# Performance work log

Measured on AMD Instinct MI355X. Metric: run time of the kernel, lower is better.

The kernel has to match this reference:

```python
import jax, jax.numpy as jnp
from jax import lax
import numpy as np


D_MODEL = 1024
BATCH = 8
SEQ = 4096
DEPTH = 1

GLA_HEADS = 4
GLA_DK = D_MODEL // (2 * GLA_HEADS)
GLA_DV = D_MODEL // GLA_HEADS
GLA_GATE_RANK = 16
GLA_GATE_NORM = 16.0
GLA_CHUNK = 64
MLA_HEADS = 8
MLA_Q_RANK = 3 * D_MODEL // 8
MLA_KV_RANK = D_MODEL // 4
MLA_NOPE = D_MODEL // 16
MLA_ROPE = D_MODEL // 32
MLA_V = D_MODEL // MLA_HEADS
MLA_QBLOCK = 128
ROPE_THETA = 10000.0
D_FF = 4 * D_MODEL
EPS = 1e-6
POS_OFFSET_MAX = 1024

GLA_QK_W = GLA_HEADS * GLA_DK
GLA_V_W = GLA_HEADS * GLA_DV
MLA_QK_HEAD = MLA_NOPE + MLA_ROPE
SPLITS = (GLA_QK_W, GLA_QK_W, GLA_V_W, GLA_V_W, GLA_GATE_RANK, GLA_GATE_RANK,
          MLA_Q_RANK, MLA_KV_RANK, MLA_ROPE, D_MODEL, D_MODEL)
D_IN = sum(SPLITS)
SPLIT_IDX = tuple(int(i) for i in np.cumsum(SPLITS)[:-1])


def rmsnorm(x, g):
    xf = x.astype(jnp.float32)
    y = xf * lax.rsqrt(jnp.mean(xf * xf, axis=-1, keepdims=True) + EPS)
    return (y * g.astype(jnp.float32)).astype(x.dtype)


def rope(x, positions):
    half = x.shape[-1] // 2
    inv = ROPE_THETA ** (-jnp.arange(half, dtype=jnp.float32) / half)
    ang = positions.astype(jnp.float32)[:, :, None] * inv
    cos = jnp.cos(ang)[:, :, None, :]
    sin = jnp.sin(ang)[:, :, None, :]
    xf = x.astype(jnp.float32)
    x1, x2 = xf[..., :half], xf[..., half:]
    return jnp.concatenate([x1 * cos - x2 * sin, x1 * sin + x2 * cos], axis=-1).astype(x.dtype)


def gla_direction(q, k, v, log_a, include_diag):
    B, S, H, DK = q.shape
    DV = v.shape[-1]
    C = GLA_CHUNK
    N = S // C

    def chunks(t):
        return t.astype(jnp.float32).reshape(B, N, C, H, t.shape[-1]).transpose(0, 3, 1, 2, 4)

    q, k, v, log_a = chunks(q), chunks(k), chunks(v), chunks(log_a)
    b = jnp.cumsum(log_a, axis=3)
    b_last = b[:, :, :, -1:, :]
    q_dec = q * jnp.exp(b)
    k_dec = k * jnp.exp(-b)
    k_end = k * jnp.exp(b_last - b)
    mask = jnp.tril(jnp.ones((C, C), dtype=bool), 0 if include_diag else -1)
    scores = jnp.where(mask, jnp.einsum('bhnck,bhnsk->bhncs', q_dec, k_dec), 0.0)
    o_intra = jnp.einsum('bhncs,bhnsv->bhncv', scores, v)

    def step(state, inp):
        qc, kc, vc, dc = inp
        o = jnp.einsum('bhck,bhkv->bhcv', qc, state)
        state = state * dc[..., None] + jnp.einsum('bhck,bhcv->bhkv', kc, vc)
        return state, o

    to_scan = lambda t: jnp.moveaxis(t, 2, 0)
    state0 = jnp.zeros((B, H, DK, DV), jnp.float32)
    _, o_inter = lax.scan(step, state0, (to_scan(q_dec), to_scan(k_end), to_scan(v),
                                         to_scan(jnp.exp(b_last[:, :, :, 0, :]))))
    o = o_intra + jnp.moveaxis(o_inter, 0, 2)
    return o.transpose(0, 2, 3, 1, 4).reshape(B, S, H, DV)


def gla_branch(gq, gk, gv, gr, z_gf, z_gb, w_gate_f, b_gate_f, w_gate_b, b_gate_b, g_gla):
    B, S, _ = gq.shape
    heads = lambda t, d: t.reshape(B, S, GLA_HEADS, d)
    q = heads(gq, GLA_DK) * (GLA_DK ** -0.5)
    k = heads(gk, GLA_DK)
    v = heads(gv, GLA_DV)
    la_f = jax.nn.log_sigmoid((z_gf @ w_gate_f + b_gate_f).astype(jnp.float32)) / GLA_GATE_NORM
    la_b = jax.nn.log_sigmoid((z_gb @ w_gate_b + b_gate_b).astype(jnp.float32)) / GLA_GATE_NORM
    flip = lambda t: t[:, ::-1]
    o_f = gla_direction(q, k, v, heads(la_f, GLA_DK), True)
    o_b = flip(gla_direction(flip(q), flip(k), flip(v), flip(heads(la_b, GLA_DK)), False))
    o = rmsnorm(o_f + o_b, g_gla.reshape(GLA_HEADS, GLA_DV))
    o = o.reshape(B, S, GLA_V_W) * jax.nn.silu(gr.astype(jnp.float32))
    return o.astype(gq.dtype)


def mla_branch(cq, ckv, kr, positions, g_q, w_uq, g_kv, w_ukv):
    B, S, _ = cq.shape
    H = MLA_HEADS
    q = (rmsnorm(cq, g_q) @ w_uq).reshape(B, S, H, MLA_QK_HEAD)
    q = jnp.concatenate([q[..., :MLA_NOPE], rope(q[..., MLA_NOPE:], positions)], axis=-1)
    q = q * (MLA_QK_HEAD ** -0.5)
    kv = (rmsnorm(ckv, g_kv) @ w_ukv).reshape(B, S, H, MLA_NOPE + MLA_V)
    k_nope, v = kv[..., :MLA_NOPE], kv[..., MLA_NOPE:]
    k_rope = rope(kr[:, :, None, :], positions)
    k = jnp.concatenate([k_nope, jnp.broadcast_to(k_rope, (B, S, H, MLA_ROPE))], axis=-1)
    nb = S // MLA_QBLOCK
    qb = q.reshape(B, nb, MLA_QBLOCK, H, MLA_QK_HEAD).transpose(1, 0, 3, 2, 4)
    kt = k.transpose(0, 2, 1, 3)
    vt = v.transpose(0, 2, 1, 3)

    def attend(qblk):
        s = jnp.einsum('bhqd,bhkd->bhqk', qblk, kt).astype(jnp.float32)
        p = jax.nn.softmax(s, axis=-1)
        return jnp.einsum('bhqk,bhkv->bhqv', p.astype(vt.dtype), vt)

    o = lax.map(attend, qb)
    return o.transpose(1, 0, 3, 2, 4).reshape(B, S, H * MLA_V)


def setup_inputs(seed: int = 0) -> dict:
    key = jax.random.key(seed)
    ks = jax.random.split(key, 24)
    f32 = jnp.float32
    L = DEPTH
    nrm = lambda k, shape, fan: jax.random.normal(k, shape, f32) * (fan ** -0.5)
    gain = lambda k, shape: 1.0 + 0.02 * jax.random.normal(k, shape, f32)
    x = jax.random.normal(ks[0], (BATCH, SEQ, D_MODEL), f32)
    positions = (jnp.arange(SEQ, dtype=jnp.int32)[None, :]
                 + jax.random.randint(ks[1], (BATCH, 1), 0, POS_OFFSET_MAX, dtype=jnp.int32))
    return {
        'x': x,
        'positions': positions,
        'g_mix': gain(ks[2], (L, D_MODEL)),
        'w_in': nrm(ks[3], (L, D_MODEL, D_IN), D_MODEL),
        'w_gate_f': nrm(ks[4], (L, GLA_GATE_RANK, GLA_QK_W), GLA_GATE_RANK),
        'b_gate_f': 0.1 * jax.random.normal(ks[5], (L, GLA_QK_W), f32),
        'w_gate_b': nrm(ks[6], (L, GLA_GATE_RANK, GLA_QK_W), GLA_GATE_RANK),
        'b_gate_b': 0.1 * jax.random.normal(ks[7], (L, GLA_QK_W), f32),
        'g_gla': gain(ks[8], (L, GLA_V_W)),
        'g_q': gain(ks[9], (L, MLA_Q_RANK)),
        'w_uq': nrm(ks[10], (L, MLA_Q_RANK, MLA_HEADS * MLA_QK_HEAD), MLA_Q_RANK),
        'g_kv': gain(ks[11], (L, MLA_KV_RANK)),
        'w_ukv': nrm(ks[12], (L, MLA_KV_RANK, MLA_HEADS * (MLA_NOPE + MLA_V)), MLA_KV_RANK),
        'w_out': nrm(ks[13], (L, D_MODEL, D_MODEL), D_MODEL),
        'g_mlp': gain(ks[14], (L, D_MODEL)),
        'w_ff1': nrm(ks[15], (L, D_MODEL, D_FF), D_MODEL),
        'w_ff2': nrm(ks[16], (L, D_FF, D_MODEL), D_FF),
        'g_final': gain(ks[17], (D_MODEL,)),
    }


def reference(x, positions, g_mix, w_in, w_gate_f, b_gate_f, w_gate_b, b_gate_b, g_gla,
              g_q, w_uq, g_kv, w_ukv, w_out, g_mlp, w_ff1, w_ff2, g_final):
    h = x
    for l in range(DEPTH):
        n = rmsnorm(h, g_mix[l])
        proj = n @ w_in[l]
        (gq, gk, gv, gr, z_gf, z_gb, cq, ckv, kr, z_ma, z_mb) = jnp.split(proj, SPLIT_IDX, axis=-1)
        y_gla = gla_branch(gq, gk, gv, gr, z_gf, z_gb, w_gate_f[l], b_gate_f[l],
                           w_gate_b[l], b_gate_b[l], g_gla[l])
        y_mla = mla_branch(cq, ckv, kr, positions, g_q[l], w_uq[l], g_kv[l], w_ukv[l])
        merged = jax.nn.sigmoid(z_ma) * y_gla + jax.nn.sigmoid(z_mb) * y_mla
        h = h + merged @ w_out[l]
        m = rmsnorm(h, g_mlp[l])
        h = h + jnp.square(jax.nn.relu(m @ w_ff1[l])) @ w_ff2[l]
    return rmsnorm(h, g_final)
```

## Files before the change

### kernel.hip

```cpp
#include <hip/hip_runtime.h>
#include <hip/hip_cooperative_groups.h>
#include <cstdio>
#include <cstdint>
namespace cg = cooperative_groups;

typedef unsigned short bf16_t;
typedef short bf16x8 __attribute__((ext_vector_type(8)));
typedef short s16x4 __attribute__((ext_vector_type(4)));
typedef float f32x2 __attribute__((ext_vector_type(2)));
typedef float f32x4 __attribute__((ext_vector_type(4)));
typedef float f32x8 __attribute__((ext_vector_type(8)));
typedef float f32x16 __attribute__((ext_vector_type(16)));
typedef unsigned u32x2 __attribute__((ext_vector_type(2)));
typedef unsigned u32x4 __attribute__((ext_vector_type(4)));
typedef _Float16 f16x8 __attribute__((ext_vector_type(8)));
#define DI __device__ __forceinline__
typedef __bf16 bf16x2_t __attribute__((ext_vector_type(2)));
DI unsigned cvt_pk_bf16(float lo, float hi) { f32x2 v = {lo, hi}; bf16x2_t b = __builtin_convertvector(v, bf16x2_t); return __builtin_bit_cast(unsigned, b); }
DI float bf2f(unsigned short b) { return __uint_as_float((unsigned)b << 16); }
DI float bflo(unsigned w) { return __uint_as_float(w << 16); }
DI float bfhi(unsigned w) { return __uint_as_float(w & 0xffff0000u); }
DI u32x4 pack8(const f32x4 a, const f32x4 b) { u32x4 w; w.x = cvt_pk_bf16(a[0], a[1]); w.y = cvt_pk_bf16(a[2], a[3]); w.z = cvt_pk_bf16(b[0], b[1]); w.w = cvt_pk_bf16(b[2], b[3]); return w; }
DI void unpack8(const u32x4 w, float* f) { f[0] = bflo(w.x); f[1] = bfhi(w.x); f[2] = bflo(w.y); f[3] = bfhi(w.y); f[4] = bflo(w.z); f[5] = bfhi(w.z); f[6] = bflo(w.w); f[7] = bfhi(w.w); }

// ... 292 lines not shown
                for (int bj = 0; bj < 2; ++bj) { const size_t off = (size_t)(row0 + ai * 128 + m * 16) * DM + colb + bj * 128;
                    pre[m][bj][0] = *(const f32x4*)(base + off); pre[m][bj][1] = *(const f32x4*)(base + off + 4); }
            asm volatile("" ::: "memory");
#pragma unroll
            for (int m = 0; m < 4; ++m) {
                const int row = row0 + ai * 128 + m * 16; float s = 0.f;
#pragma unroll
                for (int bj = 0; bj < 2; ++bj) {
                    const size_t off = (size_t)row * DM + colb + bj * 128;
                    const f32x4 v0 = pre[m][bj][0] + acc[ai][bj][m][0], v1 = pre[m][bj][1] + acc[ai][bj][m][1];
                    *(f32x4*)(out + off) = v0; *(f32x4*)(out + off + 4) = v1;
                    if (WRITE_HB) *(u32x4*)(hb + off) = pack8(v0, v1);
                    s += (v0[0] * v0[0] + v0[1] * v0[1]) + (v0[2] * v0[2] + v0[3] * v0[3]) + (v1[0] * v1[0] + v1[1] * v1[1]) + (v1[2] * v1[2] + v1[3] * v1[3]);
                }
                s += __shfl_xor(s, 16); s += __shfl_xor(s, 32);
                if (fq == 0) atomicAdd(ssq + row, s);
            }
            asm volatile("" ::: "memory");
        }
    }
};
template <bool BASE_BF16> struct EpiResB {
    static constexpr bool PERM = true, AFTER_DRAIN = false;
    const void* base; bf16_t* hb; float* ssq;
    DI void operator()(const f32x4 (&acc)[2][2][4][2], const Unit& u, int wr, int wc, int fr, int fq) const {
        const int row0 = u.pm * 256 + wr * 64 + fr; const int colb = u.pn * 256 + wc * 32 + 8 * fq;
#pragma unroll
        for (int ai = 0; ai < 2; ++ai) {
            f32x4 pre[4][2][2];
#pragma unroll
            for (int m = 0; m < 4; ++m)
#pragma unroll
                for (int bj = 0; bj < 2; ++bj) { const size_t off = (size_t)(row0 + ai * 128 + m * 16) * DM + colb + bj * 128;
                    if (BASE_BF16) { float f[8]; unpack8(*(const u32x4*)((const bf16_t*)base + off), f); pre[m][bj][0] = (f32x4){f[0], f[1], f[2], f[3]}; pre[m][bj][1] = (f32x4){f[4], f[5], f[6], f[7]}; }
                    else { pre[m][bj][0] = *(const f32x4*)((const float*)base + off); pre[m][bj][1] = *(const f32x4*)((const float*)base + off + 4); } }
            asm volatile("" ::: "memory");
#pragma unroll
            for (int m = 0; m < 4; ++m) {
                const int row = row0 + ai * 128 + m * 16; float s = 0.f;
#pragma unroll
                for (int bj = 0; bj < 2; ++bj) {
                    const size_t off = (size_t)row * DM + colb + bj * 128;
                    const f32x4 v0 = pre[m][bj][0] + acc[ai][bj][m][0], v1 = pre[m][bj][1] + acc[ai][bj][m][1];
                    *(u32x4*)(hb + off) = pack8(v0, v1);
                    s += (v0[0] * v0[0] + v0[1] * v0[1]) + (v0[2] * v0[2] + v0[3] * v0[3]) + (v1[0] * v1[0] + v1[1] * v1[1]) + (v1[2] * v1[2] + v1[3] * v1[3]);
                }
                if (ssq) { s += __shfl_xor(s, 16); s += __shfl_xor(s, 32);
                    if (fq == 0) atomicAdd(ssq + row, s); }
            }
            asm volatile("" ::: "memory");
        }
    }
};
struct EpiFF1 {
    static constexpr bool PERM = true, AFTER_DRAIN = false;
    bf16_t* ub; const float* ssq;
    DI void operator()(const f32x4 (&acc)[2][2][4][2], const Unit& u, int wr, int wc, int fr, int fq) const {
        const int row0 = u.pm * 256 + wr * 64 + fr;
#pragma unroll
        for (int ai = 0; ai < 2; ++ai)
#pragma unroll
            for (int m = 0; m < 4; ++m) {
                const int row = row0 + ai * 128 + m * 16;
                const float rs = rsqrtf(ssq[row] * (1.0f / 1024.0f) + EPS);
#pragma unroll
                for (int bj = 0; bj < 2; ++bj) {
                    f32x4 v0 = acc[ai][bj][m][0] * rs, v1 = acc[ai][bj][m][1] * rs;
#pragma unroll
                    for (int e = 0; e < 4; ++e) { const float a = fmaxf(v0[e], 0.f), b = fmaxf(v1[e], 0.f); v0[e] = a * a; v1[e] = b * b; }
                    { const int col = u.pn * 256 + bj * 128 + wc * 32 + 8 * fq;
                      *(u32x4*)(ub + (((size_t)(row >> 8) * (DFF / 64) + (col >> 6)) * 256 + (row & 255)) * 64 + (col & 63)) = pack8(v0, v1); }
                }
            }
    }
};

namespace att {
constexpr int QBLK = 32, KVBLK = 64, LDQ = 1024, LDKK = 768, LDKV = 1024;
#ifndef ATT_SDEPTH
#define ATT_SDEPTH 1
#endif
constexpr int SDEPTH = ATT_SDEPTH;
constexpr float THRL = 11.5f;
constexpr size_t SHM_V = KVBLK * 128 * 2, SHM_K = KVBLK * 256, SHM_ATTN = 3 * SHM_V + 3 * SHM_K + NWAVES * 64 * 4;
#define KSWZ(row, colB) ((row) * 256 + ((colB) ^ (((row) & 15) << 4)))
#define SBAR() __builtin_amdgcn_sched_barrier(0)
DI int crow(int r, int hi) { return (r & 3) + 8 * (r >> 2) + 4 * hi; }
DI void partialSM(f32x16& p0, f32x16& p1, float& m_reg, float& mn, float& alpha) {
  float pmax = p0[0];
#pragma unroll
  for (int r = 1; r < 16; ++r) pmax = fmaxf(pmax, p0[r]);
#pragma unroll
  for (int r = 0; r < 16; ++r) pmax = fmaxf(pmax, p1[r]);
  { auto rr = __builtin_amdgcn_permlane32_swap(__float_as_uint(pmax), __float_as_uint(pmax), false, false);
    pmax = fmaxf(__uint_as_float(rr[0]), __uint_as_float(rr[1])); }
  if (__builtin_expect(__all(pmax - m_reg <= THRL), 1)) { mn = m_reg; alpha = 1.f; }
  else { mn = fmaxf(m_reg, pmax); alpha = __builtin_amdgcn_exp2f(m_reg - mn); m_reg = mn; }
#pragma unroll
  for (int r = 0; r < 16; ++r) p0[r] = p0[r] - mn;
#pragma unroll
  for (int r = 0; r < 16; ++r) p1[r] = p1[r] - mn;
#pragma unroll
  for (int r = 0; r < 16; ++r) p0[r] = __builtin_amdgcn_exp2f(p0[r]);
}
DI void finishSM(f32x16& p0, f32x16& p1, float alpha, float& l_reg, bf16x8& pa0, bf16x8& pa1, bf16x8& pa2, bf16x8& pa3) {
#pragma unroll
  for (int r = 0; r < 16; ++r) p1[r] = __builtin_amdgcn_exp2f(p1[r]);
  float ps = 0;
#pragma unroll
  for (int r = 0; r < 16; ++r) ps += p0[r];
#pragma unroll
  for (int r = 0; r < 16; ++r) ps += p1[r];
  { auto rr = __builtin_amdgcn_permlane32_swap(__float_as_uint(ps), __float_as_uint(ps), false, false);
    ps = __uint_as_float(rr[0]) + __uint_as_float(rr[1]); }
  l_reg = l_reg * alpha + ps;
#define PK4(P, BASE, OUT) do { unsigned a0 = cvt_pk_bf16(P[BASE + 0], P[BASE + 1]), a1 = cvt_pk_bf16(P[BASE + 2], P[BASE + 3]);   \
    unsigned b0 = cvt_pk_bf16(P[BASE + 4], P[BASE + 5]), b1 = cvt_pk_bf16(P[BASE + 6], P[BASE + 7]);                              \
    auto r0 = __builtin_amdgcn_permlane32_swap(a0, b0, false, false); auto r1 = __builtin_amdgcn_permlane32_swap(a1, b1, false, false); \
    u32x4 w = {r0[0], r1[0], r0[1], r1[1]}; OUT = *reinterpret_cast<bf16x8*>(&w); } while (0)
  PK4(p0, 0, pa0); PK4(p0, 8, pa1); PK4(p1, 0, pa2); PK4(p1, 8, pa3);
#undef PK4
}
DI void qkt(f32x16& p0, f32x16& p1, const bf16_t* Ks, const bf16x8* qr, int r32, int hi) {
  p0 = f32x16{}; p1 = f32x16{};
#pragma unroll
  for (int d0 = 0; d0 < 6; ++d0) { const int cb = (d0 * 16 + hi * 8) * 2;
    bf16x8 b0 = *reinterpret_cast<const bf16x8*>((const char*)Ks + KSWZ(r32, cb));
    bf16x8 b1 = *reinterpret_cast<const bf16x8*>((const char*)Ks + KSWZ(32 + r32, cb));
    p0 = __builtin_amdgcn_mfma_f32_32x32x16_bf16(b0, qr[d0], p0, 0, 0, 0);
    p1 = __builtin_amdgcn_mfma_f32_32x32x16_bf16(b1, qr[d0], p1, 0, 0, 0); }
}
DI int v_st(int k, int c) { const int kk = (k & ~0xC) | ((k & 4) << 1) | ((k & 8) >> 1); return ((kk >> 3) * 4 + (c >> 5)) * 512 + ((kk & 7) * 32 + (c & 31)) * 2; }
DI int v_rd_base(int lane) { return ((lane & 3) << 3) | (((lane >> 2) & 3) << 6) | (((lane >> 4) & 1) << 5) | (((lane >> 5) & 1) << 8); }
constexpr int v_rd_off(int d0, int ks, int half) { return d0 * 512 + ks * 4096 + half * 2048; }
template <int OFF> DI s16x4 tr_read(int vb) {
  s16x4 r; asm volatile("ds_read_b64_tr_b16 %0, %1 offset:%2" : "=&v"(r) : "v"(vb), "i"(OFF) : "memory"); return r;
}
template <int D0> DI void pv_one(f32x16& od, int vb, bf16x8 pa0, bf16x8 pa1, bf16x8 pa2, bf16x8 pa3) {
  const s16x4 l0 = tr_read<v_rd_off(D0, 0, 0)>(vb), h0 = tr_read<v_rd_off(D0, 0, 1)>(vb), l1 = tr_read<v_rd_off(D0, 1, 0)>(vb), h1 = tr_read<v_rd_off(D0, 1, 1)>(vb);
  const s16x4 l2 = tr_read<v_rd_off(D0, 2, 0)>(vb), h2 = tr_read<v_rd_off(D0, 2, 1)>(vb), l3 = tr_read<v_rd_off(D0, 3, 0)>(vb), h3 = tr_read<v_rd_off(D0, 3, 1)>(vb);
  asm volatile("s_waitcnt lgkmcnt(0)" ::: "memory"); SBAR();
#define PK(L, H) (bf16x8){L[0], L[1], L[2], L[3], H[0], H[1], H[2], H[3]}
  od = __builtin_amdgcn_mfma_f32_32x32x16_bf16(pa0, PK(l0, h0), od, 0, 0, 0);
  od = __builtin_amdgcn_mfma_f32_32x32x16_bf16(pa1, PK(l1, h1), od, 0, 0, 0);
  od = __builtin_amdgcn_mfma_f32_32x32x16_bf16(pa2, PK(l2, h2), od, 0, 0, 0);
  od = __builtin_amdgcn_mfma_f32_32x32x16_bf16(pa3, PK(l3, h3), od, 0, 0, 0);
#undef PK
}
DI void pv_d0(f32x16* o, int vb, bf16x8 pa0, bf16x8 pa1, bf16x8 pa2, bf16x8 pa3) {
  pv_one<0>(o[0], vb, pa0, pa1, pa2, pa3); pv_one<1>(o[1], vb, pa0, pa1, pa2, pa3); pv_one<2>(o[2], vb, pa0, pa1, pa2, pa3); pv_one<3>(o[3], vb, pa0, pa1, pa2, pa3);
}
DI void attn_dense_body(const bf16_t* Qb, const bf16_t* __restrict__ Kh, const bf16_t* __restrict__ Vh, bf16_t* Ob, int seq, char* lds) {
  const int tid = threadIdx.x, wid = tid >> 6, lane = tid & 63, r32 = lane & 31, hi = lane >> 5;
  bf16_t* V_lds = (bf16_t*)lds; bf16_t* K_lds = (bf16_t*)(lds + 3 * SHM_V);
  float* ws = (float*)(lds + 3 * SHM_V + 3 * SHM_K) + wid * 64; float* li_l = ws; float* al_l = ws + 32;
  float m_reg = -1e30f, l_reg = 0; f32x16 o[4] = {}; bf16x8 qr[6];
  const bf16_t* Qw = Qb + (long)(wid * QBLK + r32) * LDQ + hi * 8;
#pragma unroll
  for (int d0 = 0; d0 < 6; ++d0) qr[d0] = *reinterpret_cast<const bf16x8*>(Qw + d0 * 16);
  const int sr = tid >> 4, sc = (tid & 15) * 8, vst0 = v_st(sr, sc), vst1 = v_st(32 + sr, sc);
  const int kr0 = tid / 12, kc0 = (tid - kr0 * 12) * 8, kr1 = (tid + 512) / 12, kc1 = ((tid + 512) - kr1 * 12) * 8;
  const bool k2 = wid < 4;
  const int kst0 = KSWZ(kr0, kc0 * 2), kst1 = KSWZ(kr1, kc1 * 2);
  const int vb0 = (int)(uintptr_t)V_lds + v_rd_base(lane);
  struct { bf16x8 vs0, vs1, ks0, ks1; } sr_[SDEPTH];
#define SLOAD(i, k0) do { sr_[i].vs0 = *(const bf16x8*)(&Vh[(long)((k0) + sr) * LDKV + sc]); sr_[i].vs1 = *(const bf16x8*)(&Vh[(long)((k0) + 32 + sr) * LDKV + sc]); \
    sr_[i].ks0 = *(const bf16x8*)(&Kh[(long)((k0) + kr0) * LDKK + kc0]); if (k2) sr_[i].ks1 = *(const bf16x8*)(&Kh[(long)((k0) + kr1) * LDKK + kc1]); } while (0)
#define SWRITE(b, i) do { *(bf16x8*)((char*)V_lds + (b) * SHM_V + vst0) = sr_[i].vs0; *(bf16x8*)((char*)V_lds + (b) * SHM_V + vst1) = sr_[i].vs1; \
    *(bf16x8*)((char*)K_lds + (b) * SHM_K + kst0) = sr_[i].ks0; if (k2) *(bf16x8*)((char*)K_lds + (b) * SHM_K + kst1) = sr_[i].ks1; } while (0)
#define SWAIT() do { if (SDEPTH == 2) asm volatile("s_waitcnt vmcnt(4)" ::: "memory"); else asm volatile("s_waitcnt vmcnt(0)" ::: "memory"); } while (0)
#define RESC(a) do { if (__any((a) < 1.f)) { if (hi == 0) al_l[r32] = (a); asm volatile("s_waitcnt lgkmcnt(0)" ::: "memory"); \
    _Pragma("unroll") for (int d = 0; d < 4; ++d) _Pragma("unroll") for (int r = 0; r < 16; ++r) o[d][r] *= al_l[crow(r, hi)]; } } while (0)
  f32x16 pA0, pA1, pB0, pB1; float mnA, mnB, alA, alB; bf16x8 pa0, pa1, pa2, pa3; const int NT = seq / KVBLK;
  constexpr int SE = 0, SO = SDEPTH - 1;
  static_assert(SDEPTH == 1, "the three-buffer loop is written for one tile of register staging");
  SLOAD(SE, 0); asm volatile("s_waitcnt vmcnt(0)" ::: "memory"); SWRITE(0, SE); __syncthreads();
  qkt(pA0, pA1, K_lds, qr, r32, hi); partialSM(pA0, pA1, m_reg, mnA, alA);
  SLOAD(SO, KVBLK);
  SWAIT(); SWRITE(1, SO); __syncthreads();
  int prv = 0, cur = 1, nxt = 2;
#define ROT3() do { const int t_ = prv; prv = cur; cur = nxt; nxt = t_; } while (0)
  for (int j = 1; j + 1 < NT; j += 2) {
    SBAR(); qkt(pB0, pB1, (bf16_t*)((char*)K_lds + cur * SHM_K), qr, r32, hi);
    finishSM(pA0, pA1, alA, l_reg, pa0, pa1, pa2, pa3); SBAR();
    SLOAD(SO, (j + 1) * KVBLK); SBAR();
    pv_d0(o, vb0 + prv * (int)SHM_V, pa0, pa1, pa2, pa3); partialSM(pB0, pB1, m_reg, mnB, alB);
    SWAIT(); SWRITE(nxt, SE);
    RESC(alB); __syncthreads(); ROT3();
    SBAR(); qkt(pA0, pA1, (bf16_t*)((char*)K_lds + cur * SHM_K), qr, r32, hi);
    finishSM(pB0, pB1, alB, l_reg, pa0, pa1, pa2, pa3); SBAR();
    SLOAD(SE, (j + 2) * KVBLK); SBAR();
    pv_d0(o, vb0 + prv * (int)SHM_V, pa0, pa1, pa2, pa3); partialSM(pA0, pA1, m_reg, mnA, alA);
    SWAIT(); SWRITE(nxt, SO);
    RESC(alA); __syncthreads(); ROT3();
  }
  SBAR(); qkt(pB0, pB1, (bf16_t*)((char*)K_lds + cur * SHM_K), qr, r32, hi);
  finishSM(pA0, pA1, alA, l_reg, pa0, pa1, pa2, pa3); SBAR();
  pv_d0(o, vb0 + prv * (int)SHM_V, pa0, pa1, pa2, pa3); partialSM(pB0, pB1, m_reg, mnB, alB);
  RESC(alB);
  finishSM(pB0, pB1, alB, l_reg, pa0, pa1, pa2, pa3); SBAR();
  pv_d0(o, vb0 + cur * (int)SHM_V, pa0, pa1, pa2, pa3);
#undef ROT3
  if (hi == 0) li_l[r32] = l_reg; asm volatile("s_waitcnt lgkmcnt(0)" ::: "memory");
  float rli[16];
#pragma unroll
  for (int r = 0; r < 16; ++r) rli[r] = __builtin_amdgcn_rcpf(li_l[crow(r, hi)]);
  bf16_t* Ow = Ob + (long)(wid * QBLK) * LDQ;
#pragma unroll
  for (int r = 0; r < 16; ++r) { const int orow = crow(r, hi);
#pragma unroll
    for (int d0 = 0; d0 < 4; ++d0) Ow[(long)orow * LDQ + d0 * 32 + r32] = (bf16_t)(cvt_pk_bf16(o[d0][r] * rli[r], 0.f) & 0xffffu); }
  __syncthreads();
#undef SLOAD
#undef SWRITE
#undef SWAIT
#undef RESC
}
}

namespace gla {
constexpr int QD_OFF = 0, KD_OFF = 17408, KE_OFF = 34816, VV_OFF = 51200, PP_OFF = 83968, DD_OFF = 93184, QROW = 272, PROW = 144;
#define GLA_BAR() do { asm volatile("s_waitcnt lgkmcnt(0)" ::: "memory"); __builtin_amdgcn_s_barrier(); asm volatile("" ::: "memory"); } while (0)
#define MFMA32(a, b, c) __builtin_amdgcn_mfma_f32_32x32x16_bf16((a), (b), (c), 0, 0, 0)
DI bf16x8 pack_step(const f32x16& x, int s) {
    u32x4 p; p.x = cvt_pk_bf16(x[8 * s], x[8 * s + 1]); p.y = cvt_pk_bf16(x[8 * s + 2], x[8 * s + 3]); p.z = cvt_pk_bf16(x[8 * s + 4], x[8 * s + 5]); p.w = cvt_pk_bf16(x[8 * s + 6], x[8 * s + 7]);
    return __builtin_bit_cast(bf16x8, p);
}
template <int DIR> DI void unit(int b, int h, const bf16_t* __restrict__ gqkv, const _Float16* __restrict__ bc, bf16_t* __restrict__ oo, char* lds) {
    using att::v_st; using att::v_rd_base; using att::v_rd_off; using att::tr_read; using att::crow;
    const int tid = threadIdx.x, lane = tid & 63, wid = tid >> 6, r32 = lane & 31, hi = lane >> 5, fr = lane & 15, fq = lane >> 4;
    const int t = tid >> 3, g = tid & 7, sr = tid >> 4, sc = (tid & 15) * 8;
    char* QD = lds + QD_OFF; char* KD = lds + KD_OFF; char* KE = lds + KE_OFF; char* VV = lds + VV_OFF; char* PP = lds + PP_OFF; float* DD = (float*)(lds + DD_OFF);
    const int vst0 = v_st(sr, sc), vst1 = v_st(32 + sr, sc), kst0 = v_st(t, 16 * g), kst1 = v_st(t, 16 * g + 8);
    const int vb = (int)(uintptr_t)VV + (wid >> 2) * 16384 + (wid & 3) * 512 + v_rd_base(lane), keb = (int)(uintptr_t)KE + v_rd_base(lane);
    f32x16 st[4] = {};
    u32x4 q0, q1, k0, k1; f16x8 b0, b1, l0, l1; bf16x8 vs0, vs1, vs2, vs3;
#define GLOAD(ci_) do { const int chunk_ = DIR ? 63 - (ci_) : (ci_); const long row0_ = (long)b * SEQ + chunk_ * 64; \
        const bf16_t* qp_ = gqkv + (row0_ + t) * 2048 + h * 128 + g * 16; q0 = *(const u32x4*)qp_; q1 = *(const u32x4*)(qp_ + 8); k0 = *(const u32x4*)(qp_ + 512); k1 = *(const u32x4*)(qp_ + 520); \
        const _Float16* bp_ = bc + (row0_ + t) * 512 + h * 128 + g * 16; b0 = *(const f16x8*)bp_; b1 = *(const f16x8*)(bp_ + 8); \
        const _Float16* lp_ = bc + (row0_ + (DIR ? 0 : 63)) * 512 + h * 128 + g * 16; l0 = *(const f16x8*)lp_; l1 = *(const f16x8*)(lp_ + 8); \
        const bf16_t* vp_ = gqkv + (row0_ + sr) * 2048 + 1024 + h * 256 + sc; vs0 = *(const bf16x8*)vp_; vs1 = *(const bf16x8*)(vp_ + 128); vs2 = *(const bf16x8*)(vp_ + 32 * 2048); vs3 = *(const bf16x8*)(vp_ + 32 * 2048 + 128); } while (0)
    GLOAD(0);
    for (int ci = 0; ci < 64; ++ci) {
        const int chunk = DIR ? 63 - ci : ci; const long row0 = (long)b * SEQ + chunk * 64;
        { float qf[16], kf[16]; unpack8(q0, qf); unpack8(q1, qf + 8); unpack8(k0, kf); unpack8(k1, kf + 8);
          float qd[16], kd[16], ke[16], dl[16];
#pragma unroll
          for (int j = 0; j < 16; ++j) { const float bb = (float)(j < 8 ? b0[j & 7] : b1[j & 7]), ll = (float)(j < 8 ? l0[j & 7] : l1[j & 7]);
              qd[j] = qf[j] * GLA_QSCALE * __builtin_amdgcn_exp2f(bb); kd[j] = kf[j] * __builtin_amdgcn_exp2f(-bb); ke[j] = kf[j] * __builtin_amdgcn_exp2f(ll - bb); dl[j] = __builtin_amdgcn_exp2f(ll); }
          u32x4 w;
          w.x = cvt_pk_bf16(qd[0], qd[1]); w.y = cvt_pk_bf16(qd[2], qd[3]); w.z = cvt_pk_bf16(qd[4], qd[5]); w.w = cvt_pk_bf16(qd[6], qd[7]); *(u32x4*)(QD + t * QROW + g * 32) = w;
          w.x = cvt_pk_bf16(qd[8], qd[9]); w.y = cvt_pk_bf16(qd[10], qd[11]); w.z = cvt_pk_bf16(qd[12], qd[13]); w.w = cvt_pk_bf16(qd[14], qd[15]); *(u32x4*)(QD + t * QROW + g * 32 + 16) = w;
          w.x = cvt_pk_bf16(kd[0], kd[1]); w.y = cvt_pk_bf16(kd[2], kd[3]); w.z = cvt_pk_bf16(kd[4], kd[5]); w.w = cvt_pk_bf16(kd[6], kd[7]); *(u32x4*)(KD + t * QROW + g * 32) = w;
          w.x = cvt_pk_bf16(kd[8], kd[9]); w.y = cvt_pk_bf16(kd[10], kd[11]); w.z = cvt_pk_bf16(kd[12], kd[13]); w.w = cvt_pk_bf16(kd[14], kd[15]); *(u32x4*)(KD + t * QROW + g * 32 + 16) = w;
          w.x = cvt_pk_bf16(ke[0], ke[1]); w.y = cvt_pk_bf16(ke[2], ke[3]); w.z = cvt_pk_bf16(ke[4], ke[5]); w.w = cvt_pk_bf16(ke[6], ke[7]); *(u32x4*)(KE + kst0) = w;
          w.x = cvt_pk_bf16(ke[8], ke[9]); w.y = cvt_pk_bf16(ke[10], ke[11]); w.z = cvt_pk_bf16(ke[12], ke[13]); w.w = cvt_pk_bf16(ke[14], ke[15]); *(u32x4*)(KE + kst1) = w;
          if (t == (DIR ? 0 : 63)) {
#pragma unroll
              for (int j = 0; j < 16; ++j) DD[16 * g + j] = dl[j]; }
          *(bf16x8*)(VV + vst0) = vs0; *(bf16x8*)(VV + 16384 + vst0) = vs1; *(bf16x8*)(VV + vst1) = vs2; *(bf16x8*)(VV + 16384 + vst1) = vs3; }
        if (ci + 1 < 64) GLOAD(ci + 1);
        GLA_BAR();
        { const int ti = wid >> 1, jb = (wid & 1) * 2; f32x4 s0 = {0.f, 0.f, 0.f, 0.f}, s1 = s0;
#pragma unroll
          for (int ks = 0; ks < 4; ++ks) {
              const bf16x8 af = *(const bf16x8*)(QD + (16 * ti + fr) * QROW + (ks * 32 + fq * 8) * 2);
              const bf16x8 bf0 = *(const bf16x8*)(KD + (16 * jb + fr) * QROW + (ks * 32 + fq * 8) * 2), bf1 = *(const bf16x8*)(KD + (16 * jb + 16 + fr) * QROW + (ks * 32 + fq * 8) * 2);
              s0 = __builtin_amdgcn_mfma_f32_16x16x32_bf16(af, bf0, s0, 0, 0, 0); s1 = __builtin_amdgcn_mfma_f32_16x16x32_bf16(af, bf1, s1, 0, 0, 0); }
#pragma unroll
          for (int r = 0; r < 4; ++r) { const int tt = 16 * ti + 4 * fq + r, c0 = 16 * jb + fr, c1 = c0 + 16;
              const bool keep0 = DIR ? (c0 > tt) : (c0 <= tt), keep1 = DIR ? (c1 > tt) : (c1 <= tt);
              *(bf16_t*)(PP + tt * PROW + c0 * 2) = (bf16_t)(cvt_pk_bf16(keep0 ? s0[r] : 0.f, 0.f) & 0xffffu);
              *(bf16_t*)(PP + tt * PROW + c1 * 2) = (bf16_t)(cvt_pk_bf16(keep1 ? s1[r] : 0.f, 0.f) & 0xffffu); } }
        GLA_BAR();
        { bf16x8 vf[4];
          { const s16x4 a0 = tr_read<v_rd_off(0, 0, 0)>(vb), c0 = tr_read<v_rd_off(0, 0, 1)>(vb), a1 = tr_read<v_rd_off(0, 1, 0)>(vb), c1 = tr_read<v_rd_off(0, 1, 1)>(vb);
            const s16x4 a2 = tr_read<v_rd_off(0, 2, 0)>(vb), c2 = tr_read<v_rd_off(0, 2, 1)>(vb), a3 = tr_read<v_rd_off(0, 3, 0)>(vb), c3 = tr_read<v_rd_off(0, 3, 1)>(vb);
            asm volatile("s_waitcnt lgkmcnt(0)" ::: "memory"); __builtin_amdgcn_sched_barrier(0);
#define PKV(L, H) (bf16x8){L[0], L[1], L[2], L[3], H[0], H[1], H[2], H[3]}
            vf[0] = PKV(a0, c0); vf[1] = PKV(a1, c1); vf[2] = PKV(a2, c2); vf[3] = PKV(a3, c3); }
          f32x16 o0 = {}, o1 = {};
#pragma unroll
          for (int ks = 0; ks < 4; ++ks) {
              const bf16x8 pa0 = *(const bf16x8*)(PP + r32 * PROW + (16 * ks + 8 * hi) * 2), pa1 = *(const bf16x8*)(PP + (32 + r32) * PROW + (16 * ks + 8 * hi) * 2);
              o0 = MFMA32(pa0, vf[ks], o0); o1 = MFMA32(pa1, vf[ks], o1); }
// ... 140 lines not shown
            const unsigned og = xb_add(&bar[XB_TOP], 1u);
            const unsigned tg = og / nx;
            if (og + 1u == (tg + 1u) * nx) xb_add(&bar[XB_TOPGEN], 1u);
            else XB_SPIN(xb_ld(&bar[XB_TOPGEN]) == tg, bar);
            __builtin_amdgcn_fence(__ATOMIC_ACQUIRE, "agent");
            xb_add(&bar[XB_XGEN(b.x)], 1u);
            asm volatile("s_waitcnt vmcnt(0)" ::: "memory");
        } else {
            XB_SPIN(xb_ld(&bar[XB_XGEN(b.x)]) == gen, bar);
            __builtin_amdgcn_fence(__ATOMIC_ACQUIRE, "agent");
            asm volatile("s_waitcnt vmcnt(0)" ::: "memory");
        }
    }
    __syncthreads();
}

constexpr int NPHASE = 10;
__global__ void __launch_bounds__(NTHR, 2) fwd_megakernel(Args a) {
    extern __shared__ __attribute__((aligned(16))) unsigned char lds[];
    cg::grid_group grid = cg::this_grid();
    LAS unsigned char* ldsl = (LAS unsigned char*)lds;
    const int tid = threadIdx.x, lane = tid & 63, wave = __builtin_amdgcn_readfirstlane(tid >> 6);
    const int G = gridDim.x, bid = blockIdx.x;
    const int gw = bid * NWAVES + wave, NGW = G * NWAVES; const long gt = (long)bid * NTHR + tid, NGT = (long)G * NTHR;
#define WSP(T_, off) ((T_*)(a.ws + (off)))
#define WinA WSP(bf16_t, WS_WINA)
#define WinB WSP(bf16_t, WS_WINB)
#define Wuq WSP(bf16_t, WS_WUQ)
#define Wukv WSP(bf16_t, WS_WUKV)
#define Wout WSP(bf16_t, WS_WOUT)
#define W1 WSP(bf16_t, WS_W1)
#define W2 WSP(bf16_t, WS_W2)
#define ropec WSP(float, WS_ROPEC)
#define ropes WSP(float, WS_ROPES)
#define ssq_q WSP(float, WS_SSQ)
#define ssq_kv (WSP(float, WS_SSQ) + T)
#define ssq_h (WSP(float, WS_SSQ) + 2 * T)
#define ssq_h2 (WSP(float, WS_SSQ) + 3 * T)
#define ctl WSP(int, WS_CTL)
#define XN WSP(bf16_t, WS_XN)
#define MERGED WSP(bf16_t, WS_MERGED)
#define GQKV WSP(bf16_t, WS_GQKV)
#define KB WSP(bf16_t, WS_K)
#define VB WSP(bf16_t, WS_V)
#define GATES WSP(bf16_t, WS_GATES)
#define UB WSP(bf16_t, WS_U)
#define QO WSP(bf16_t, WS_QO)
#define SMALL WSP(bf16_t, WS_SMALL)
#define OB WSP(bf16_t, WS_OB)
#define HB WSP(bf16_t, WS_HB)
#define BCF ((_Float16*)a.out)
#define BCB ((_Float16*)a.out + (size_t)T * 512)
#define OF ((bf16_t*)((unsigned char*)a.out + 64 * MiB))
    const int lo = a.ph_lo, hi_ = a.ph_hi;
    LAS int* misc = (LAS int*)(ldsl + LDS_MISC);
    if (tid == 0) { const int x = (int)(__builtin_amdgcn_s_getreg((3 << 11) | 20) & 0xFu); misc[0] = x; misc[1] = atomicAdd(ctl + 16 + x, 1); }
    if (tid == 0) { misc[8] = 0; misc[9] = 0; }
    __syncthreads();
    int cvirt = bid;
    const XcdBarrier xbar = xcd_barrier_post((unsigned*)(ctl + 1024), (volatile LAS unsigned*)(misc + 8));
#ifndef DBG_MASK
#define DBG_MASK 0x3ff
#endif
#define IN(k) (lo <= (k) && (k) < hi_ && ((DBG_MASK >> (k)) & 1))
#define SEAM(k) do { if (IN(k) && IN((k) + 1)) xcd_barrier(xbar); } while (0)

    if (IN(0)) {
        LAS float* scr = (LAS float*)(ldsl + wave * 16384);
        constexpr int J0 = 16 * 64, J1 = 16 * 22, J4 = 6 * 24, J5 = 4 * 48;
        constexpr int NITEMS = J0 + J1 + J4 + J5;
        for (int it = gw; it < NITEMS; it += NGW) {
            int r = it;
            if (r < J0) { tr_item(a.w_in, 5824, 0, 1024, WinA, 0, nullptr, scr, r, 64, lane); continue; } r -= J0;
            if (r < J1) { tr_item(a.w_in, 5824, 3072, 1024, WinA, 2048, nullptr, scr, r, 22, lane); continue; } r -= J1;
            if (r < J4) { tr_item(a.w_uq, 768, 0, 384, Wuq, 0, a.g_q, scr, r, 24, lane); continue; } r -= J4;
            tr_item(a.w_ukv, 1536, 0, 256, Wukv, 0, a.g_kv, scr, r, 48, lane);
        }
        for (long i = gt; i < 64 * 1024 / 8; i += NGT) *(u32x4*)(WinA + (size_t)2752 * 1024 + i * 8) = (u32x4){0u, 0u, 0u, 0u};
        for (int m0 = gw; m0 < T; m0 += 4 * NGW) {
            const f32x4* gr = (const f32x4*)a.g_mix + lane; f32x4 v[4][4];
#pragma unroll
            for (int k = 0; k < 4; ++k) { const int m = m0 + k * NGW; if (m < T) { const f32x4* xr = (const f32x4*)(a.x + (size_t)m * DM) + lane;
#pragma unroll
                for (int j = 0; j < 4; ++j) v[k][j] = xr[64 * j]; } }
#pragma unroll
            for (int k = 0; k < 4; ++k) { const int m = m0 + k * NGW; if (m < T) { float s2 = 0.f;
#pragma unroll
                for (int j = 0; j < 4; ++j) s2 += (v[k][j].x * v[k][j].x + v[k][j].y * v[k][j].y) + (v[k][j].z * v[k][j].z + v[k][j].w * v[k][j].w);
                const float rstd = rsqrtf(wave_sum(s2) * (1.f / DM) + EPS);
                u32x2* o8 = (u32x2*)(XN + (size_t)m * DM) + lane;
#pragma unroll
                for (int j = 0; j < 4; ++j) { const f32x4 g = gr[64 * j]; const f32x4 w = v[k][j] * rstd * g; u32x2 p; p.x = cvt_pk_bf16(w.x, w.y); p.y = cvt_pk_bf16(w.z, w.w); o8[64 * j] = p; } } }
        }
        for (long i = gt; i < (long)T * 16; i += NGT) {
            const int t = (int)(i >> 4), k = (int)(i & 15);
            const float inv = exp2f(-(float)k * (13.287712379549449f / 16.0f)); const float ang = (float)a.pos[t] * inv;
            float sn, cs; sincosf(ang, &sn, &cs); ropec[i] = cs; ropes[i] = sn;
        }
        for (long i = gt; i < (long)T * 4; i += NGT) ssq_q[i] = 0.f;
    }
    SEAM(0);
    if (IN(0) && IN(1) && (G & 7) == 0) {
        bool ok = misc[0] < 8;
#pragma unroll
        for (int j = 0; j < 8; ++j) ok = ok && (__hip_atomic_load(ctl + 16 + j, __ATOMIC_RELAXED, __HIP_MEMORY_SCOPE_AGENT) == (G >> 3));
        if (ok) cvirt = misc[1] * 8 + misc[0];
    }
    if (IN(1)) {
        pg8::Gemm g{XN, WinA, T, NA, DM, DM, DM}; pg8::StaticOrder S; S.init(T, NA, G, cvirt);
        EpiP1a E{GQKV, SMALL, ssq_q, ssq_kv};
        pg8::gemm_phase<EpiP1a, pg8::StaticOrder, true, true>(ldsl, g, S, E);
    }
    SEAM(1);
    if (IN(2)) {
#ifndef DBG_P2
#define DBG_P2 15
#endif
        { pg8::Gemm g{SMALL + 32, Wuq, T, 768, 384, LDSM, 384}; pg8::StaticOrder S; S.init(T, 768, G, cvirt);
          EpiQ E{QO, ssq_q, ropec, ropes};
          pg8::gemm_phase<EpiQ, pg8::StaticOrder, true, true>(ldsl, g, S, E); }
        { pg8::Gemm g{SMALL + 416, Wukv, T, 1536, 256, LDSM, 256}; pg8::StaticOrder S; S.init(T, 1536, G, cvirt);
          EpiKV E{KB, VB, ssq_kv};
          pg8::gemm_phase<EpiKV, pg8::StaticOrder, true, true>(ldsl, g, S, E); }
        for (long i = gt; i < (long)T * 8; i += NGT) {
            const long t = i >> 3; const int h = (int)(i & 7);
            float x[32], c[16], sn[16];
            const bf16_t* kp = SMALL + t * LDSM + 672;
            unpack8(*(const u32x4*)kp, x); unpack8(*(const u32x4*)(kp + 8), x + 8); unpack8(*(const u32x4*)(kp + 16), x + 16); unpack8(*(const u32x4*)(kp + 24), x + 24);
#pragma unroll
            for (int q = 0; q < 4; ++q) { const f32x4 cv = *(const f32x4*)(ropec + t * 16 + 4 * q), sv = *(const f32x4*)(ropes + t * 16 + 4 * q);
                c[4 * q] = cv[0]; c[4 * q + 1] = cv[1]; c[4 * q + 2] = cv[2]; c[4 * q + 3] = cv[3]; sn[4 * q] = sv[0]; sn[4 * q + 1] = sv[1]; sn[4 * q + 2] = sv[2]; sn[4 * q + 3] = sv[3]; }
            float o[32];
#pragma unroll
            for (int k = 0; k < 16; ++k) { o[k] = x[k] * c[k] - x[16 + k] * sn[k]; o[16 + k] = x[k] * sn[k] + x[16 + k] * c[k]; }
            bf16_t* dst = KB + t * 768 + h * 96 + 64;
#pragma unroll
            for (int q = 0; q < 4; ++q) { u32x4 w; w.x = cvt_pk_bf16(o[8 * q], o[8 * q + 1]); w.y = cvt_pk_bf16(o[8 * q + 2], o[8 * q + 3]); w.z = cvt_pk_bf16(o[8 * q + 4], o[8 * q + 5]); w.w = cvt_pk_bf16(o[8 * q + 6], o[8 * q + 7]);
                *(u32x4*)(dst + 8 * q) = w; }
        }
        for (int unit = bid; unit < T / 64; unit += G) {
            float* zs = (float*)lds; const long row0 = (long)unit * 64;
            __syncthreads();
            { const int t = tid >> 3, c4 = (tid & 7) * 4; const u32x2 w = *(const u32x2*)(SMALL + (row0 + t) * LDSM + c4);
              zs[t * 32 + c4] = bflo(w.x); zs[t * 32 + c4 + 1] = bfhi(w.x); zs[t * 32 + c4 + 2] = bflo(w.y); zs[t * 32 + c4 + 3] = bfhi(w.y); }
            __syncthreads();
            float wf[16], wb[16];
#pragma unroll
            for (int r = 0; r < 16; ++r) { wf[r] = a.w_gate_f[r * 512 + tid]; wb[r] = a.w_gate_b[r * 512 + tid]; }
            const float bf_ = a.b_gate_f[tid], bb_ = a.b_gate_b[tid];
            float run = 0.f;
            for (int t = 0; t < 64; ++t) { float pre = bf_;
#pragma unroll
                for (int r = 0; r < 16; ++r) pre = fmaf(zs[t * 32 + r], wf[r], pre);
                run += logsig2_(pre) * (1.0f / 16.0f); BCF[(row0 + t) * 512 + tid] = (_Float16)run; }
            run = 0.f;
            for (int t = 63; t >= 0; --t) { float pre = bb_;
#pragma unroll
                for (int r = 0; r < 16; ++r) pre = fmaf(zs[t * 32 + 16 + r], wb[r], pre);
                run += logsig2_(pre) * (1.0f / 16.0f); BCB[(row0 + t) * 512 + tid] = (_Float16)run; }
        }
        __syncthreads();
    }
    SEAM(2);
    if (IN(3)) {
        LAS int* sidx = (LAS int*)(ldsl + LDS_MISC + 64);
#define FETCH(dst) do { __syncthreads(); if (tid == 0) *sidx = atomicAdd(ctl, 1); __syncthreads(); dst = *sidx; } while (0)
        int idx; FETCH(idx);
#ifndef DBG_NOGLA
        while (idx < 64) {
            const int b = idx >> 3, h = (idx >> 1) & 3;
#ifdef GLA_NAIVE
            if (idx & 1) gla_naive_unit<1>(b, h, GQKV, BCB, OB, lds); else gla_naive_unit<0>(b, h, GQKV, BCF, OF, lds);
#else
            if (idx & 1) gla::unit<1>(b, h, GQKV, BCB, OB, (char*)lds); else gla::unit<0>(b, h, GQKV, BCF, OF, (char*)lds);
#endif
            FETCH(idx);
        }
#endif
#ifndef DBG_NOATT
        while (idx < 64 + 1024) {
            const int u = idx - 64, bh = u >> 4, qb = u & 15, b = bh >> 3, h = bh & 7;
            const size_t rowq = (size_t)b * SEQ + qb * 256, rowk = (size_t)b * SEQ;
            att::attn_dense_body(QO + rowq * 1024 + h * 128, KB + rowk * 768 + h * 96, VB + rowk * 1024 + h * 128, QO + rowq * 1024 + h * 128, SEQ, (char*)lds);
            FETCH(idx);
        }
#endif
        {
            constexpr int J2 = 16 * 32, J3 = 16 * 64, J6 = 16 * 32, J7 = 16 * 128, J8 = 64 * 32, NLATE = J2 + J3 + J6 + J7 + J8, NFILL = NLATE / 16;
            static_assert(NLATE % 16 == 0, "filler units are 16 items each");
            LAS float* scr = (LAS float*)(ldsl + wave * 16384);
            while (idx < 64 + 1024 + NFILL) {
                const int base = (idx - (64 + 1024)) * 16 + wave * 2;
                for (int q = 0; q < 2; ++q) {
                    int r = base + q;
                    if (r < J2) { tr_item(a.w_in, 5824, 2048, 1024, WinB, 0, nullptr, scr, r, 32, lane); continue; } r -= J2;
                    if (r < J3) { tr_item(a.w_in, 5824, 3776, 1024, WinB, 1024, nullptr, scr, r, 64, lane); continue; } r -= J3;
                    if (r < J6) { tr_item(a.w_out, 1024, 0, 1024, Wout, 0, nullptr, scr, r, 32, lane); continue; } r -= J6;
                    if (r < J7) { tr_item(a.w_ff1, 4096, 0, 1024, W1, 0, a.g_mlp, scr, r, 128, lane); continue; } r -= J7;
                    tr_item(a.w_ff2, 1024, 0, 4096, W2, 0, nullptr, scr, r, 32, lane, -(DFF / 64));
                }
                FETCH(idx);
            }
        }
#undef FETCH
    }
    SEAM(3);
    if (IN(4)) {
        pg8::Gemm g{XN, WinB, T, NG, DM, DM, DM}; pg8::StaticOrder S; S.init(T, NG, G, cvirt);
        EpiGates E{GATES};
        pg8::gemm_phase<EpiGates, pg8::StaticOrder, true, true>(ldsl, g, S, E);
    }
    SEAM(4);
    if (IN(5)) {
        for (int m0 = gw; m0 < T; m0 += 2 * NGW) {
            u32x4 ld[2][12];
#pragma unroll
            for (int k = 0; k < 2; ++k) { const int m = m0 + k * NGW; if (m < T) { const size_t r1 = (size_t)m * 1024 + lane * 8; const bf16_t* gp = GATES + (size_t)m * NG + lane * 8;
#pragma unroll
                for (int j = 0; j < 2; ++j) { ld[k][6 * j + 0] = *(const u32x4*)(OF + r1 + 512 * j); ld[k][6 * j + 1] = *(const u32x4*)(OB + r1 + 512 * j); ld[k][6 * j + 2] = *(const u32x4*)(QO + r1 + 512 * j);
                    ld[k][6 * j + 3] = *(const u32x4*)(gp + 512 * j); ld[k][6 * j + 4] = *(const u32x4*)(gp + 1024 + 512 * j); ld[k][6 * j + 5] = *(const u32x4*)(gp + 2048 + 512 * j); } } }
            f32x4 gg[2][2];
#pragma unroll
            for (int j = 0; j < 2; ++j) { gg[j][0] = *(const f32x4*)(a.g_gla + lane * 8 + 512 * j); gg[j][1] = *(const f32x4*)(a.g_gla + lane * 8 + 512 * j + 4); }
#pragma unroll
            for (int k = 0; k < 2; ++k) { const int m = m0 + k * NGW; if (m < T) { const size_t r1 = (size_t)m * 1024 + lane * 8;
#pragma unroll
                for (int j = 0; j < 2; ++j) {
                    float of[8], ob[8], ym[8], gr[8], za[8], zb[8];
                    unpack8(ld[k][6 * j + 0], of); unpack8(ld[k][6 * j + 1], ob); unpack8(ld[k][6 * j + 2], ym); unpack8(ld[k][6 * j + 3], gr); unpack8(ld[k][6 * j + 4], za); unpack8(ld[k][6 * j + 5], zb);
                    float s2 = 0.f;
#pragma unroll
                    for (int e = 0; e < 8; ++e) { of[e] += ob[e]; s2 += of[e] * of[e]; }
                    s2 += __shfl_xor(s2, 1); s2 += __shfl_xor(s2, 2); s2 += __shfl_xor(s2, 4); s2 += __shfl_xor(s2, 8); s2 += __shfl_xor(s2, 16);
                    const float rstd = rsqrtf(s2 * (1.f / 256.f) + EPS);
                    float res[8];
#pragma unroll
                    for (int e = 0; e < 8; ++e) { const float y = of[e] * rstd * gg[j][e >> 2][e & 3] * gr[e]; res[e] = za[e] * y + zb[e] * ym[e]; }
                    u32x4 w; w.x = cvt_pk_bf16(res[0], res[1]); w.y = cvt_pk_bf16(res[2], res[3]); w.z = cvt_pk_bf16(res[4], res[5]); w.w = cvt_pk_bf16(res[6], res[7]);
                    *(u32x4*)(MERGED + r1 + 512 * j) = w; } } }
        }
    }
    SEAM(5);
    if (IN(6)) {
        pg8::Gemm g{MERGED, Wout, T, DM, DM, DM, DM}; pg8::StaticOrder S; S.init(T, DM, G, cvirt);
        EpiResB<false> E{a.x, HB, ssq_h};
        pg8::gemm_phase<EpiResB<false>, pg8::StaticOrder, true, true>(ldsl, g, S, E);
    }
    SEAM(6);
    if (IN(7)) {
        pg8::Gemm g{HB, W1, T, DFF, DM, DM, DM}; pg8::StaticOrder S; S.init(T, DFF, G, cvirt);
        EpiFF1 E{UB, ssq_h};
        pg8::gemm_phase<EpiFF1, pg8::StaticOrder, true, true>(ldsl, g, S, E);
    }
    SEAM(7);
    if (IN(8)) {
        pg8::Gemm g{UB, W2, T, DM, DFF, 64, 64, 256u * 64u * 2u, (unsigned)(DFF / 64) * 256u * 64u * 2u, 256u * 64u * 2u, (unsigned)(DFF / 64) * 256u * 64u * 2u}; pg8::ReverseOrder S; S.init(T, DM, G, cvirt);
        EpiResB<true> E{HB, MERGED, nullptr};
        pg8::gemm_phase<EpiResB<true>, pg8::ReverseOrder, true, true>(ldsl, g, S, E);
    }
    SEAM(8);
    if (IN(9)) {
        for (int m0 = gw; m0 < T; m0 += 8 * NGW) {
            u32x2 v[8][4];
#pragma unroll
            for (int k = 0; k < 8; ++k) { const int m = m0 + k * NGW; if (m < T) { const u32x2* hp = (const u32x2*)(MERGED + (size_t)m * DM) + lane;
#pragma unroll
                for (int j = 0; j < 4; ++j) v[k][j] = hp[64 * j]; } }
            f32x4 g4[4];
#pragma unroll
            for (int j = 0; j < 4; ++j) g4[j] = ((const f32x4*)a.g_final)[lane + 64 * j];
#pragma unroll
            for (int k = 0; k < 8; ++k) { const int m = m0 + k * NGW; if (m < T) {
                float s2 = 0.f;
#pragma unroll
                for (int j = 0; j < 4; ++j) { const float f0 = bflo(v[k][j].x), f1 = bfhi(v[k][j].x), f2 = bflo(v[k][j].y), f3 = bfhi(v[k][j].y); s2 += (f0 * f0 + f1 * f1) + (f2 * f2 + f3 * f3); }
                const float rstd = rsqrtf(wave_sum(s2) * (1.f / DM) + EPS); f32x4* op = (f32x4*)(a.out + (size_t)m * DM) + lane;
#pragma unroll
                for (int j = 0; j < 4; ++j) __builtin_nontemporal_store((f32x4){bflo(v[k][j].x), bfhi(v[k][j].x), bflo(v[k][j].y), bfhi(v[k][j].y)} * rstd * g4[j], op + 64 * j); } }
        }
    }
    if (a.ph_hi > NPHASE) grid.sync();
#undef IN
#undef SEAM
}

#ifndef MK_PER_PHASE
#define MK_PER_PHASE 0
#endif
extern "C" void kernel_launch(void* const* d_in, const int* in_sizes, int n_in, void* d_out, int out_size, void* d_ws, size_t ws_size, hipStream_t stream) {
    static int grid = 0;
    if (grid == 0) {
        if (n_in != 18 || in_sizes[0] != T * DM || out_size != T * DM || ws_size < WS_END) { fprintf(stderr, "kernel_launch: unexpected shapes (n_in %d in0 %d out %d ws %zu)\n", n_in, n_in > 0 ? in_sizes[0] : -1, out_size, ws_size); grid = -1; return; }
        int dev = 0, cus = 0, per_cu = 0;
        hipGetDevice(&dev); hipDeviceGetAttribute(&cus, hipDeviceAttributeMultiprocessorCount, dev);
        if (hipFuncSetAttribute((const void*)fwd_megakernel, hipFuncAttributeMaxDynamicSharedMemorySize, LDS_BYTES) != hipSuccess) { fprintf(stderr, "kernel_launch: hipFuncSetAttribute failed\n"); grid = -1; return; }
        if (hipOccupancyMaxActiveBlocksPerMultiprocessor(&per_cu, (const void*)fwd_megakernel, NTHR, LDS_BYTES) != hipSuccess || per_cu < 1) { fprintf(stderr, "kernel_launch: occupancy query says %d\n", per_cu); per_cu = 1; }
        (void)hipGetLastError();
        grid = cus * 1;
    }
    if (grid < 0) return;
    if (hipMemsetAsync((char*)d_ws + WS_CTL, 0, 32768, stream) != hipSuccess) { fprintf(stderr, "kernel_launch: memset failed\n"); return; }
    Args a{};
    a.x = (const float*)d_in[0]; a.pos = (const int*)d_in[1]; a.g_mix = (const float*)d_in[2]; a.w_in = (const float*)d_in[3]; a.w_gate_f = (const float*)d_in[4]; a.b_gate_f = (const float*)d_in[5];
// ... 13 lines not shown
```

Measured before the change: 1.966 ms.

## Switch attention K/V staging to two LDS buffers and use nontemporal loads

The attention inner loop drops from three rotating LDS buffers to two fixed ones, which frees LDS and could let more blocks run per CU. The price is an extra __syncthreads before each shared-memory write, so loads overlap less with compute. It also adds an optional SDEPTH==2 register-prefetch path, and marks the one-pass loads of x and the GLA/MLA merge inputs as nontemporal to reduce cache pollution.

```diff
diff --git a/kernel.hip b/kernel.hip
--- a/kernel.hip
+++ b/kernel.hip
@@ -398,7 +398,7 @@
 #endif
 constexpr int SDEPTH = ATT_SDEPTH;
 constexpr float THRL = 11.5f;
-constexpr size_t SHM_V = KVBLK * 128 * 2, SHM_K = KVBLK * 256, SHM_ATTN = 3 * SHM_V + 3 * SHM_K + NWAVES * 64 * 4;
+constexpr size_t SHM_V = KVBLK * 128 * 2, SHM_K = KVBLK * 256, SHM_ATTN = 2 * SHM_V + 2 * SHM_K + NWAVES * 64 * 4;
 #define KSWZ(row, colB) ((row) * 256 + ((colB) ^ (((row) & 15) << 4)))
 #define SBAR() __builtin_amdgcn_sched_barrier(0)
 DI int crow(int r, int hi) { return (r & 3) + 8 * (r >> 2) + 4 * hi; }
@@ -468,8 +468,8 @@
 }
 DI void attn_dense_body(const bf16_t* Qb, const bf16_t* __restrict__ Kh, const bf16_t* __restrict__ Vh, bf16_t* Ob, int seq, char* lds) {
   const int tid = threadIdx.x, wid = tid >> 6, lane = tid & 63, r32 = lane & 31, hi = lane >> 5;
-  bf16_t* V_lds = (bf16_t*)lds; bf16_t* K_lds = (bf16_t*)(lds + 3 * SHM_V);
-  float* ws = (float*)(lds + 3 * SHM_V + 3 * SHM_K) + wid * 64; float* li_l = ws; float* al_l = ws + 32;
+  bf16_t* V_lds = (bf16_t*)lds; bf16_t* K_lds = (bf16_t*)(lds + 2 * SHM_V);
+  float* ws = (float*)(lds + 2 * SHM_V + 2 * SHM_K) + wid * 64; float* li_l = ws; float* al_l = ws + 32;
   float m_reg = -1e30f, l_reg = 0; f32x16 o[4] = {}; bf16x8 qr[6];
   const bf16_t* Qw = Qb + (long)(wid * QBLK + r32) * LDQ + hi * 8;
 #pragma unroll
@@ -489,34 +489,30 @@
     _Pragma("unroll") for (int d = 0; d < 4; ++d) _Pragma("unroll") for (int r = 0; r < 16; ++r) o[d][r] *= al_l[crow(r, hi)]; } } while (0)
   f32x16 pA0, pA1, pB0, pB1; float mnA, mnB, alA, alB; bf16x8 pa0, pa1, pa2, pa3; const int NT = seq / KVBLK;
   constexpr int SE = 0, SO = SDEPTH - 1;
-  static_assert(SDEPTH == 1, "the three-buffer loop is written for one tile of register staging");
   SLOAD(SE, 0); asm volatile("s_waitcnt vmcnt(0)" ::: "memory"); SWRITE(0, SE); __syncthreads();
   qkt(pA0, pA1, K_lds, qr, r32, hi); partialSM(pA0, pA1, m_reg, mnA, alA);
-  SLOAD(SO, KVBLK);
+  SLOAD(SO, KVBLK); if (SDEPTH == 2) { if (2 < NT) SLOAD(SE, 2 * KVBLK); }
   SWAIT(); SWRITE(1, SO); __syncthreads();
-  int prv = 0, cur = 1, nxt = 2;
-#define ROT3() do { const int t_ = prv; prv = cur; cur = nxt; nxt = t_; } while (0)
   for (int j = 1; j + 1 < NT; j += 2) {
-    SBAR(); qkt(pB0, pB1, (bf16_t*)((char*)K_lds + cur * SHM_K), qr, r32, hi);
+    SBAR(); qkt(pB0, pB1, (bf16_t*)((char*)K_lds + SHM_K), qr, r32, hi);
     finishSM(pA0, pA1, alA, l_reg, pa0, pa1, pa2, pa3); SBAR();
-    SLOAD(SO, (j + 1) * KVBLK); SBAR();
-    pv_d0(o, vb0 + prv * (int)SHM_V, pa0, pa1, pa2, pa3); partialSM(pB0, pB1, m_reg, mnB, alB);
-    SWAIT(); SWRITE(nxt, SE);
-    RESC(alB); __syncthreads(); ROT3();
-    SBAR(); qkt(pA0, pA1, (bf16_t*)((char*)K_lds + cur * SHM_K), qr, r32, hi);
+    SLOAD(SO, (j + SDEPTH) * KVBLK); SBAR();
+    pv_d0(o, vb0, pa0, pa1, pa2, pa3); partialSM(pB0, pB1, m_reg, mnB, alB);
+    __syncthreads(); SWAIT(); SWRITE(0, SE);
+    RESC(alB); __syncthreads();
+    SBAR(); qkt(pA0, pA1, K_lds, qr, r32, hi);
     finishSM(pB0, pB1, alB, l_reg, pa0, pa1, pa2, pa3); SBAR();
-    SLOAD(SE, (j + 2) * KVBLK); SBAR();
-    pv_d0(o, vb0 + prv * (int)SHM_V, pa0, pa1, pa2, pa3); partialSM(pA0, pA1, m_reg, mnA, alA);
-    SWAIT(); SWRITE(nxt, SO);
-    RESC(alA); __syncthreads(); ROT3();
+    if (SDEPTH == 1 || j + 3 < NT) SLOAD(SE, (j + 1 + SDEPTH) * KVBLK); SBAR();
+    pv_d0(o, vb0 + (int)SHM_V, pa0, pa1, pa2, pa3); partialSM(pA0, pA1, m_reg, mnA, alA);
+    __syncthreads(); SWAIT(); SWRITE(1, SO);
+    RESC(alA); __syncthreads();
   }
-  SBAR(); qkt(pB0, pB1, (bf16_t*)((char*)K_lds + cur * SHM_K), qr, r32, hi);
+  SBAR(); qkt(pB0, pB1, (bf16_t*)((char*)K_lds + SHM_K), qr, r32, hi);
   finishSM(pA0, pA1, alA, l_reg, pa0, pa1, pa2, pa3); SBAR();
-  pv_d0(o, vb0 + prv * (int)SHM_V, pa0, pa1, pa2, pa3); partialSM(pB0, pB1, m_reg, mnB, alB);
-  RESC(alB);
+  pv_d0(o, vb0, pa0, pa1, pa2, pa3); partialSM(pB0, pB1, m_reg, mnB, alB);
+  __syncthreads(); RESC(alB);
   finishSM(pB0, pB1, alB, l_reg, pa0, pa1, pa2, pa3); SBAR();
-  pv_d0(o, vb0 + cur * (int)SHM_V, pa0, pa1, pa2, pa3);
-#undef ROT3
+  pv_d0(o, vb0 + (int)SHM_V, pa0, pa1, pa2, pa3);
   if (hi == 0) li_l[r32] = l_reg; asm volatile("s_waitcnt lgkmcnt(0)" ::: "memory");
   float rli[16];
 #pragma unroll
@@ -823,7 +819,7 @@
 #pragma unroll
             for (int k = 0; k < 4; ++k) { const int m = m0 + k * NGW; if (m < T) { const f32x4* xr = (const f32x4*)(a.x + (size_t)m * DM) + lane;
 #pragma unroll
-                for (int j = 0; j < 4; ++j) v[k][j] = xr[64 * j]; } }
+                for (int j = 0; j < 4; ++j) v[k][j] = __builtin_nontemporal_load(xr + 64 * j); } }
 #pragma unroll
             for (int k = 0; k < 4; ++k) { const int m = m0 + k * NGW; if (m < T) { float s2 = 0.f;
 #pragma unroll
@@ -958,8 +954,8 @@
 #pragma unroll
             for (int k = 0; k < 2; ++k) { const int m = m0 + k * NGW; if (m < T) { const size_t r1 = (size_t)m * 1024 + lane * 8; const bf16_t* gp = GATES + (size_t)m * NG + lane * 8;
 #pragma unroll
-                for (int j = 0; j < 2; ++j) { ld[k][6 * j + 0] = *(const u32x4*)(OF + r1 + 512 * j); ld[k][6 * j + 1] = *(const u32x4*)(OB + r1 + 512 * j); ld[k][6 * j + 2] = *(const u32x4*)(QO + r1 + 512 * j);
-                    ld[k][6 * j + 3] = *(const u32x4*)(gp + 512 * j); ld[k][6 * j + 4] = *(const u32x4*)(gp + 1024 + 512 * j); ld[k][6 * j + 5] = *(const u32x4*)(gp + 2048 + 512 * j); } } }
+                for (int j = 0; j < 2; ++j) { ld[k][6 * j + 0] = __builtin_nontemporal_load((const u32x4*)(OF + r1 + 512 * j)); ld[k][6 * j + 1] = __builtin_nontemporal_load((const u32x4*)(OB + r1 + 512 * j)); ld[k][6 * j + 2] = __builtin_nontemporal_load((const u32x4*)(QO + r1 + 512 * j));
+                    ld[k][6 * j + 3] = __builtin_nontemporal_load((const u32x4*)(gp + 512 * j)); ld[k][6 * j + 4] = __builtin_nontemporal_load((const u32x4*)(gp + 1024 + 512 * j)); ld[k][6 * j + 5] = __builtin_nontemporal_load((const u32x4*)(gp + 2048 + 512 * j)); } } }
             f32x4 gg[2][2];
 #pragma unroll
             for (int j = 0; j < 2; ++j) { gg[j][0] = *(const f32x4*)(a.g_gla + lane * 8 + 512 * j); gg[j][1] = *(const f32x4*)(a.g_gla + lane * 8 + 512 * j + 4); }
```

Result: faster. 1.918 ms (-2.4%).
